# Kernel tuning notes

Measured on AMD Instinct MI355X. Metric: run time of the kernel, lower is better.

The kernel has to match this reference:

```python
"""Hybrid post-norm decoder trunk: DEPTH layers, each with a parallel-branch token-mixing sublayer
(short gated convolution | HGRN2 gated linear recurrence | 4-head memory cross-attention, merged by
per-channel sigmoid gates, then one output projection) followed by a squared-ReLU MLP sublayer, both with
DeepNorm post-LayerNorm residuals.

Inputs:  x (BATCH, SEQ, D_MODEL) float32, mem (BATCH, MEM_LEN, D_MODEL) float32, plus per-layer stacked params.
Output:  (BATCH, SEQ, D_MODEL).
"""
import jax, jax.numpy as jnp
from jax import lax
import numpy as np

D_MODEL = 1024
BATCH = 16
SEQ = 4096
DEPTH = 4

MEM_LEN = 256
CONV_WIDTH = 512
CONV_K = 3
HG_HEADS = 4
HG_F = 128
HG_I = 128
HG_QK = HG_HEADS * HG_F
HG_WIDTH = HG_HEADS * HG_I
HG_CHUNK = 32
MEM_HEADS = 4
MEM_HEAD_DIM = 128
MEM_WIDTH = MEM_HEADS * MEM_HEAD_DIM
N_BRANCH = 3
BRANCH_WIDTH = 512
D_FF = 4 * D_MODEL
ALPHA = (2.0 * DEPTH) ** 0.25
BETA = (8.0 * DEPTH) ** -0.25
LN_EPS = 1e-5
RMS_EPS = 1e-6
IN_SPLITS = (CONV_WIDTH, CONV_WIDTH, CONV_WIDTH, HG_QK, HG_QK, HG_WIDTH, HG_WIDTH, MEM_WIDTH, D_MODEL, D_MODEL, D_MODEL)
IN_COLS = sum(IN_SPLITS)


def _layer_norm(x, g, b):
    xf = x.astype(jnp.float32)
    mu = jnp.mean(xf, axis=-1, keepdims=True)
    var = jnp.mean(jnp.square(xf - mu), axis=-1, keepdims=True)
    y = (xf - mu) * lax.rsqrt(var + LN_EPS) * g.astype(jnp.float32) + b.astype(jnp.float32)
    return y.astype(x.dtype)


def _short_conv_mixer(gate_b, gate_c, h, conv_w):
    '''LFM2-style: B * conv3(C * h), causal depthwise width-3 convolution over positions.'''
    u = gate_c * h
    seq = u.shape[1]
    u_pad = jnp.pad(u, ((0, 0), (CONV_K - 1, 0), (0, 0)))
    y = u_pad[:, 0:seq] * conv_w[0]
    for tap in range(1, CONV_K):
        y = y + u_pad[:, tap:tap + seq] * conv_w[tap]
    return gate_b * y


def _hgrn2_mixer(q, f_logit, i, g, lb, norm_w):
    '''HGRN2 per head: f_t = lb + (1-lb) sigmoid(W_f x), S_t = diag(f_t) S_{t-1} + (1-f_t) i_t^T,
    o_t = S_t^T swish(q_t); per-head RMSNorm, output gate silu(g). Chunkwise form.'''
    bsz, seq, _ = q.shape
    n_chunk = seq // HG_CHUNK
    f32 = jnp.float32
    fl = f_logit.astype(f32)
    lb = lb.astype(f32)
    sig = jax.nn.sigmoid(fl)
    log_f = jnp.log(lb + (1.0 - lb) * sig)
    k = (1.0 - lb) * jax.nn.sigmoid(-fl)

    def to_chunks(t, d):
        return t.reshape(bsz, n_chunk, HG_CHUNK, HG_HEADS, d).transpose(0, 3, 1, 2, 4)

    qc = to_chunks(jax.nn.silu(q.astype(f32)), HG_F)
    kc = to_chunks(k, HG_F)
    vc = to_chunks(i.astype(f32), HG_I)
    bc = jnp.cumsum(to_chunks(log_f, HG_F), axis=3)
    b_ref = bc[:, :, :, HG_CHUNK // 2 - 1:HG_CHUNK // 2, :]
    b_last = bc[:, :, :, -1:, :]

    causal = jnp.tril(jnp.ones((HG_CHUNK, HG_CHUNK), dtype=bool))
    scores = jnp.einsum('bhntf,bhnsf->bhnts', qc * jnp.exp(bc - b_ref), kc * jnp.exp(b_ref - bc))
    scores = jnp.where(causal, scores, 0.0)
    o_intra = jnp.einsum('bhnts,bhnsv->bhntv', scores, vc)

    q_in = qc * jnp.exp(bc)
    k_out = kc * jnp.exp(b_last - bc)
    decay = jnp.exp(b_last[:, :, :, 0, :])

    def step(state, xs):
        q_n, k_n, v_n, dec_n = xs
        o_n = jnp.einsum('bhtf,bhfv->bhtv', q_n, state)
        state = dec_n[..., None] * state + jnp.einsum('bhsf,bhsv->bhfv', k_n, v_n)
        return state, o_n

    xs = (jnp.moveaxis(q_in, 2, 0), jnp.moveaxis(k_out, 2, 0), jnp.moveaxis(vc, 2, 0), jnp.moveaxis(decay, 2, 0))
    init = jnp.zeros((bsz, HG_HEADS, HG_F, HG_I), f32)
    _, o_inter = lax.scan(step, init, xs)
    o = o_intra + jnp.moveaxis(o_inter, 0, 2)

    o = o.transpose(0, 2, 3, 1, 4).reshape(bsz, seq, HG_HEADS, HG_I)
    o = o * lax.rsqrt(jnp.mean(o * o, axis=-1, keepdims=True) + RMS_EPS) * norm_w.astype(f32)
    o = o.reshape(bsz, seq, HG_WIDTH) * jax.nn.silu(g.astype(f32))
    return o.astype(q.dtype)


def _memory_attention(q, mem_k, mem_v):
    '''4-head cross-attention from every position into the fixed memory tokens.'''
    bsz, seq, _ = q.shape
    qh = q.reshape(bsz, seq, MEM_HEADS, MEM_HEAD_DIM)
    kh = mem_k.reshape(bsz, MEM_LEN, MEM_HEADS, MEM_HEAD_DIM)
    vh = mem_v.reshape(bsz, MEM_LEN, MEM_HEADS, MEM_HEAD_DIM)
    s = jnp.einsum('bthd,bmhd->bhtm', qh, kh).astype(jnp.float32) * (MEM_HEAD_DIM ** -0.5)
    p = jax.nn.softmax(s, axis=-1).astype(vh.dtype)
    o = jnp.einsum('bhtm,bmhd->bthd', p, vh)
    return o.reshape(bsz, seq, MEM_WIDTH)


def _hybrid_layer(x, mem, lb, w_in, conv_w, hg_norm_w, w_mem_k, w_mem_v, w_branch, b_gate, w_o,
                  ln1_g, ln1_b, w_up, w_down, ln2_g, ln2_b):
    bsz, seq, _ = x.shape
    proj = jnp.einsum('bsd,dc->bsc', x, w_in)
    split_idx = [int(v) for v in np.cumsum(IN_SPLITS)[:-1]]
    cb, cc, ch, hq, hf, hi, hg, mq, ga, gb, gc = jnp.split(proj, split_idx, axis=-1)

    y_a = _short_conv_mixer(cb, cc, ch, conv_w)
    y_b = _hgrn2_mixer(hq, hf, hi, hg, lb, hg_norm_w)
    y_c = _memory_attention(mq, jnp.einsum('bmd,dw->bmw', mem, w_mem_k), jnp.einsum('bmd,dw->bmw', mem, w_mem_v))

    b_ga, b_gb, b_gc = jnp.split(b_gate, N_BRANCH, axis=-1)
    merged = (jax.nn.sigmoid(ga + b_ga) * jnp.einsum('bsw,wd->bsd', y_a, w_branch[0])
              + jax.nn.sigmoid(gb + b_gb) * jnp.einsum('bsw,wd->bsd', y_b, w_branch[1])
              + jax.nn.sigmoid(gc + b_gc) * jnp.einsum('bsw,wd->bsd', y_c, w_branch[2]))
    mixed = jnp.einsum('bsd,de->bse', merged, w_o)
    x = _layer_norm(ALPHA * x + mixed, ln1_g, ln1_b)

    h = jnp.square(jax.nn.relu(jnp.einsum('bsd,df->bsf', x, w_up)))
    x = _layer_norm(ALPHA * x + jnp.einsum('bsf,fd->bsd', h, w_down), ln2_g, ln2_b)
    return x


def setup_inputs(seed: int = 0) -> dict:
    key = jax.random.key(seed)
    ks = jax.random.split(key, 20)
    nrm = jax.random.normal
    f32 = jnp.float32
    return {
        'x': nrm(ks[0], (BATCH, SEQ, D_MODEL), f32),
        'mem': nrm(ks[1], (BATCH, MEM_LEN, D_MODEL), f32),
        'lower_bounds': 0.02 * nrm(ks[2], (DEPTH, HG_QK), f32),
        'w_in': nrm(ks[3], (DEPTH, D_MODEL, IN_COLS), f32) * D_MODEL ** -0.5,
        'conv_w': nrm(ks[4], (DEPTH, CONV_K, CONV_WIDTH), f32) * CONV_K ** -0.5,
        'hg_norm_w': 1.0 + 0.02 * nrm(ks[5], (DEPTH, HG_I), f32),
        'w_mem_k': nrm(ks[6], (DEPTH, D_MODEL, MEM_WIDTH), f32) * D_MODEL ** -0.5,
        'w_mem_v': nrm(ks[7], (DEPTH, D_MODEL, MEM_WIDTH), f32) * (D_MODEL ** -0.5 * BETA),
        'w_branch': nrm(ks[8], (DEPTH, N_BRANCH, BRANCH_WIDTH, D_MODEL), f32) * (BRANCH_WIDTH ** -0.5 * BETA),
        'b_gate': 0.02 * nrm(ks[9], (DEPTH, N_BRANCH * D_MODEL), f32),
        'w_o': nrm(ks[10], (DEPTH, D_MODEL, D_MODEL), f32) * (D_MODEL ** -0.5 * BETA),
        'ln1_g': 1.0 + 0.02 * nrm(ks[11], (DEPTH, D_MODEL), f32),
        'ln1_b': 0.02 * nrm(ks[12], (DEPTH, D_MODEL), f32),
        'w_up': nrm(ks[13], (DEPTH, D_MODEL, D_FF), f32) * (D_MODEL ** -0.5 * BETA),
        'w_down': nrm(ks[14], (DEPTH, D_FF, D_MODEL), f32) * (D_FF ** -0.5 * BETA),
        'ln2_g': 1.0 + 0.02 * nrm(ks[15], (DEPTH, D_MODEL), f32),
        'ln2_b': 0.02 * nrm(ks[16], (DEPTH, D_MODEL), f32),
    }


def reference(x, mem, lower_bounds, w_in, conv_w, hg_norm_w, w_mem_k, w_mem_v, w_branch, b_gate, w_o,
              ln1_g, ln1_b, w_up, w_down, ln2_g, ln2_b):
    lb_soft = jax.nn.softmax(lower_bounds.astype(jnp.float32), axis=0)
    lb_all = jnp.cumsum(lb_soft, axis=0) - lb_soft[0:1]
    for layer in range(DEPTH):
        x = _hybrid_layer(x, mem, lb_all[layer], w_in[layer], conv_w[layer], hg_norm_w[layer],
                          w_mem_k[layer], w_mem_v[layer], w_branch[layer], b_gate[layer], w_o[layer],
                          ln1_g[layer], ln1_b[layer], w_up[layer], w_down[layer], ln2_g[layer], ln2_b[layer])
    return x
```

## Files before the change

kernel.hip:

```cpp
#include <hip/hip_runtime.h>
#include <hip/hip_cooperative_groups.h>
#include <cstdio>
#include <cstdint>
namespace cg = cooperative_groups;

#define LAS __attribute__((address_space(3)))
typedef unsigned short bf16_t;
typedef short bf16x8 __attribute__((ext_vector_type(8)));
typedef short s16x4 __attribute__((ext_vector_type(4)));
typedef float f32x4 __attribute__((ext_vector_type(4)));
typedef unsigned u32x4 __attribute__((ext_vector_type(4)));
typedef unsigned u32x2 __attribute__((ext_vector_type(2)));

constexpr int M = 65536, D = 1024, INC = 7168, FF = 4096, SEQ = 4096, NBATCH = 16, MEML = 256, DEPTH = 4;
constexpr int RC = 32768, NCH = M / RC, BPC = RC / SEQ;
constexpr int YW = 1536;
constexpr int C_CB = 0, C_CC = 512, C_CH = 1024, C_HQ = 1536, C_HF = 2048, C_HI = 2560, C_HG = 3072, C_MQ = 3584, C_G = 4096;
constexpr float ALPHA = 1.6817928305074292f, LN_EPS = 1e-5f, RMS_EPS = 1e-6f;
constexpr int HSEG = 256, NSEG = SEQ / HSEG;

constexpr size_t MiB = 1u << 20;
constexpr size_t WS_WIN = 0, WS_WKV = 56 * MiB, WS_WB = 64 * MiB, WS_WO = 76 * MiB, WS_WUP = 84 * MiB, WS_WDN = 116 * MiB;
constexpr size_t WS_XN = 148 * MiB, WS_MEMB = 276 * MiB, WS_MKV = 284 * MiB, WS_Y = 316 * MiB, WS_MG = 412 * MiB;
constexpr size_t WS_SLOC = 476 * MiB, WS_DLOC = 508 * MiB, WS_PROJ = 512 * MiB, WS_H = WS_PROJ, WS_END = 960 * MiB;
static_assert(WS_PROJ + (size_t)RC * INC * 2 <= WS_END && WS_H + (size_t)RC * FF * 2 <= WS_END, "ws map");
static_assert((size_t)BPC * 4 * NSEG * 128 * 128 * 4 <= WS_DLOC - WS_SLOC, "ws map");

constexpr int LDS_BYTES = 147456;

typedef float f32x2_t __attribute__((ext_vector_type(2))); typedef __bf16 bf16x2_t __attribute__((ext_vector_type(2)));
__device__ __forceinline__ unsigned cvt_pk_bf16_c(float lo, float hi) { f32x2_t v = {lo, hi}; bf16x2_t b = __builtin_convertvector(v, bf16x2_t); return __builtin_bit_cast(unsigned, b); }
__device__ __forceinline__ unsigned cvt_pk_bf16(float lo, float hi) { unsigned r; asm volatile("v_cvt_pk_bf16_f32 %0, %1, %2" : "=v"(r) : "v"(lo), "v"(hi)); return r; }
__device__ __forceinline__ unsigned short f2bf(float f) { return (unsigned short)(cvt_pk_bf16_c(f, 0.f) & 0xffffu); }
__device__ __forceinline__ float bf2f(unsigned short b) { return __uint_as_float((unsigned)b << 16); }
__device__ __forceinline__ float bflo(unsigned w) { return __uint_as_float(w << 16); }
__device__ __forceinline__ float bfhi(unsigned w) { return __uint_as_float(w & 0xffff0000u); }
__device__ __forceinline__ float sigmoidf_(float x) { return 1.0f / (1.0f + __expf(-x)); }
__device__ __forceinline__ float wave_sum(float v) {
#pragma unroll
    for (int o = 1; o < 64; o <<= 1) v += __shfl_xor(v, o);
    return v;
}
#define LDS_WAIT() asm volatile("s_waitcnt lgkmcnt(0)" ::: "memory")
__device__ __forceinline__ int opaque_tid() { int t = threadIdx.x; asm volatile("" : "+v"(t)); return t; }

namespace pg8 {
constexpr int BM = 256, BK = 64, HALF = 128, HTB = HALF * BK * 2, STAGE_BYTES = 8 * HTB, NXCD = 8, WGM = 8;
__device__ __forceinline__ int lds_byte(int r, int c) { const int st = (r >> 4) * 2 + (c >> 5), rr = r & 15, cc = c & 31, ob = rr * 64 + cc * 2; return st * 1024 + (ob ^ (((ob >> 9) & 1) << 5)); }
__device__ __forceinline__ void stage_rc(int b, int& R, int& C) { const int st = b / 1024, sb = b % 1024, swz = sb ^ (((sb >> 9) & 1) << 5); R = (st >> 1) * 16 + swz / 64; C = (st & 1) * 32 + (swz % 64) / 2; }
__device__ __forceinline__ int perm32(int rho) { const int n = rho >> 4, i = rho & 15; return 8 * (i >> 2) + 4 * n + (i & 3); }

struct Unit { int pm, pn, sub; };
struct Gemm { const bf16_t* A; const bf16_t* Bt; int lda, ldb, K; };

struct Order {
    int nM, nN, nwg, G, c, nsub;
    __device__ __forceinline__ void init(int nM_, int nN_, int G_, int c_, int nsub_) { nM = nM_; nN = nN_; nwg = nM * nN; G = G_; c = c_; nsub = nsub_; }
    __device__ __forceinline__ bool next(int i, Unit& u) const {
        const int ti = i / nsub; u.sub = i - ti * nsub;
        const long L = (long)ti * G + c; if (L >= nwg) return false;
        int wgid = (int)L; { const int q = nwg / NXCD, r = nwg % NXCD, xcd = wgid % NXCD, off = wgid / NXCD; wgid = (xcd < r ? xcd * (q + 1) : r * (q + 1) + (xcd - r) * q) + off; }
        const int nig = WGM * nN, gid = wgid / nig, fm = gid * WGM, gsz = (nM - fm) < WGM ? (nM - fm) : WGM;
        u.pm = fm + ((wgid % nig) % gsz); u.pn = (wgid % nig) / gsz; return true;
    }
};

template <int MODE> struct EpiStore {
    static constexpr bool PERM = true;
    bf16_t* O; int ldc; const float* bias;
    __device__ __forceinline__ bool keep(const Unit&) const { return false; }
    __device__ __forceinline__ void operator()(f32x4 (&acc)[2][2][4][2], const Unit& u, int wr, int wc, int fr, int fq) const {
        const int row0 = u.pm * BM + wr * 64 + fr; const int col0 = u.pn * BM + wc * 32 + 8 * fq;
        const bool gate = (MODE == 1) && (u.pn * BM >= C_G);
#pragma unroll
        for (int bj = 0; bj < 2; ++bj) {
            f32x4 b0 = (f32x4){0.f, 0.f, 0.f, 0.f}, b1 = b0;
            if (MODE == 1) { if (gate) { b0 = *(const f32x4*)(bias + col0 - C_G + bj * HALF); b1 = *(const f32x4*)(bias + col0 - C_G + bj * HALF + 4); } }
#pragma unroll
            for (int ai = 0; ai < 2; ++ai)
#pragma unroll
                for (int m = 0; m < 4; ++m) {
                    bf16_t* rowp = O + (size_t)(row0 + ai * HALF + m * 16) * ldc + col0 + bj * HALF;
                    f32x4 v0 = acc[ai][bj][m][0], v1 = acc[ai][bj][m][1];
                    if (MODE == 1) { if (gate) {
#pragma unroll
                        for (int j = 0; j < 4; ++j) { v0[j] = sigmoidf_(v0[j] + b0[j]); v1[j] = sigmoidf_(v1[j] + b1[j]); } } }
                    if (MODE == 2) {
#pragma unroll
                        for (int j = 0; j < 4; ++j) { const float a = fmaxf(v0[j], 0.f), b = fmaxf(v1[j], 0.f); v0[j] = a * a; v1[j] = b * b; } }
                    u32x4 w; w.x = cvt_pk_bf16(v0[0], v0[1]); w.y = cvt_pk_bf16(v0[2], v0[3]); w.z = cvt_pk_bf16(v1[0], v1[1]); w.w = cvt_pk_bf16(v1[2], v1[3]);
                    *(u32x4*)rowp = w;
                    asm volatile("" ::: "memory");
                }
        }
    }
};
struct EpiGate {
    static constexpr bool PERM = true;
    const bf16_t* P; bf16_t* O;
    __device__ __forceinline__ bool keep(const Unit& u) const { return u.sub < 2; }
    __device__ __forceinline__ void operator()(f32x4 (&acc)[2][2][4][2], const Unit& u, int wr, int wc, int fr, int fq) const {
        const int row0 = u.pm * BM + wr * 64 + fr; const int col0 = u.pn * BM + wc * 32 + 8 * fq;
        const bool last = (u.sub == 2);
#pragma unroll
        for (int ai = 0; ai < 2; ++ai)
#pragma unroll
            for (int m = 0; m < 4; ++m) {
                const size_t row = (size_t)(row0 + ai * HALF + m * 16);
#pragma unroll
                for (int bj = 0; bj < 2; ++bj) {
                    const bf16_t* gp = P + row * INC + C_G + u.sub * 1024 + col0 + bj * HALF;
                    const u32x4 ga = *(const u32x4*)gp;
                    float s[8] = {bflo(ga.x), bfhi(ga.x), bflo(ga.y), bfhi(ga.y), bflo(ga.z), bfhi(ga.z), bflo(ga.w), bfhi(ga.w)};
                    if (!last) {
                        const u32x4 gb = *(const u32x4*)(gp + 1024);
                        const float t[8] = {bflo(gb.x), bfhi(gb.x), bflo(gb.y), bfhi(gb.y), bflo(gb.z), bfhi(gb.z), bflo(gb.w), bfhi(gb.w)};
#pragma unroll
                        for (int j = 0; j < 8; ++j) s[j] = s[j] * __builtin_amdgcn_rcpf(fmaxf(t[j], 1e-30f));
                    }
                    f32x4 v0 = acc[ai][bj][m][0], v1 = acc[ai][bj][m][1];
#pragma unroll
                    for (int j = 0; j < 4; ++j) { v0[j] *= s[j]; v1[j] *= s[4 + j]; }
                    if (last) {
                        u32x4 w; w.x = cvt_pk_bf16(v0[0], v0[1]); w.y = cvt_pk_bf16(v0[2], v0[3]); w.z = cvt_pk_bf16(v1[0], v1[1]); w.w = cvt_pk_bf16(v1[2], v1[3]);
                        *(u32x4*)(O + row * D + col0 + bj * HALF) = w;
                    } else { acc[ai][bj][m][0] = v0; acc[ai][bj][m][1] = v1; }
                    asm volatile("" ::: "memory");
                }
            }
    }
};
struct EpiRes {
    static constexpr bool PERM = false;
    const float* base; float* out;
    __device__ __forceinline__ bool keep(const Unit&) const { return false; }
    __device__ __forceinline__ void operator()(f32x4 (&acc)[2][2][4][2], const Unit& u, int wr, int wc, int fr, int fq) const {
        const int row0 = u.pm * BM + wr * 64 + fr; const int col0 = u.pn * BM + wc * 32 + 4 * fq;
#pragma unroll
        for (int ai = 0; ai < 2; ++ai)
#pragma unroll
            for (int m = 0; m < 4; ++m) {
                const size_t off = (size_t)(row0 + ai * HALF + m * 16) * D + col0;
#pragma unroll
                for (int bj = 0; bj < 2; ++bj)
#pragma unroll
                    for (int n = 0; n < 2; ++n) { const f32x4 b = *(const f32x4*)(base + off + bj * HALF + n * 16); *(f32x4*)(out + off + bj * HALF + n * 16) = b * ALPHA + acc[ai][bj][m][n]; }
                asm volatile("" ::: "memory");
            }
    }
};

template <class Epi>
__device__ __forceinline__ void gemm_phase(LAS unsigned char* lds, const Gemm g, const Order& S, const Epi& E) {
    const int tid = opaque_tid(), wid = __builtin_amdgcn_readfirstlane(tid >> 6), lane = tid & 63, wr = wid >> 2, wc = wid & 3, fr = lane & 15, fq = lane >> 4;
    const int K = g.K, nt = K / BK;
    unsigned voffA[2], voffB[2];
#pragma unroll
    for (int i = 0; i < 2; ++i) { int R, C; stage_rc(tid * 16 + i * 8192, R, C); const int Rb = Epi::PERM ? ((R & ~31) + perm32(R & 31)) : R;
        voffA[i] = (unsigned)(R * g.lda + C) * 2u; voffB[i] = (unsigned)(Rb * g.ldb + C) * 2u; }
    const size_t kstep = (size_t)(BK * 2);
    const size_t hA = (size_t)HALF * g.lda * 2, hB = (size_t)HALF * g.ldb * 2, tA = 2 * hA, tB = 2 * hB;
    const unsigned ldsw = (unsigned)wid * 1024u;
    const int aoff = lds_byte(wr * 64 + fr, fq * 8), boff = lds_byte(wc * 32 + fr, fq * 8);
#define PG8_SA(b, h) (((b) * 2 + (h)) * HTB)
#define PG8_SB(b, h) ((4 + (b) * 2 + (h)) * HTB)
#define PG8_STAGE(bufoff, gbase, voff) do { _Pragma("unroll") for (int _i = 0; _i < 2; ++_i) \
        __builtin_amdgcn_global_load_lds((const unsigned*)((const char*)(gbase) + (voff)[_i]), (LAS unsigned*)(lds + (bufoff) + ldsw + _i * 8192), 16, 0, 0); } while (0)
#define PG8_LDA(dst, b, h) do { _Pragma("unroll") for (int m = 0; m < 4; ++m) _Pragma("unroll") for (int k = 0; k < 2; ++k) dst[m][k] = *(const LAS bf16x8*)(lds + PG8_SA(b, h) + aoff + m * 2048 + k * 1024); } while (0)
#define PG8_LDB(dst, b, h) do { _Pragma("unroll") for (int n = 0; n < 2; ++n) _Pragma("unroll") for (int k = 0; k < 2; ++k) dst[n][k] = *(const LAS bf16x8*)(lds + PG8_SB(b, h) + boff + n * 2048 + k * 1024); } while (0)
#define PG8_MMA(ai, bj, At, Bt) do { __builtin_amdgcn_s_setprio(1); _Pragma("unroll") for (int m = 0; m < 4; ++m) _Pragma("unroll") for (int n = 0; n < 2; ++n) _Pragma("unroll") for (int k = 0; k < 2; ++k) \
        acc[ai][bj][m][n] = __builtin_amdgcn_mfma_f32_16x16x32_bf16(Bt[n][k], At[m][k], acc[ai][bj][m][n], 0, 0, 0); __builtin_amdgcn_s_setprio(0); } while (0)
#define PG8_WAIT_V(n) asm volatile("s_waitcnt vmcnt(" #n ")" ::: "memory")
#define PG8_WAIT_L(n) asm volatile("s_waitcnt lgkmcnt(" #n ")" ::: "memory")
#define PG8_BAR __builtin_amdgcn_s_barrier()
#define PG8_SCHED __builtin_amdgcn_sched_barrier(0)
#define PG8_UA(u) ((const char*)g.A + (size_t)(u).pm * tA + (size_t)(u).sub * K * 2)
#define PG8_UB(u) ((const char*)g.Bt + (size_t)(u).pn * tB + (size_t)(u).sub * K * 2)
    Unit cur, nxt; int ui = 0;
    if (!S.next(0, cur)) return;
    f32x4 acc[2][2][4][2];
#pragma unroll
    for (int a = 0; a < 2; ++a)
#pragma unroll
        for (int b = 0; b < 2; ++b)
#pragma unroll
            for (int m = 0; m < 4; ++m)
#pragma unroll
                for (int n = 0; n < 2; ++n) acc[a][b][m][n] = (f32x4){0.f, 0.f, 0.f, 0.f};
    bf16x8 At[4][2], B0[2][2], B1[2][2];
    const char* cA = PG8_UA(cur); const char* cB = PG8_UB(cur);
    PG8_STAGE(PG8_SB(0, 0), cB, voffB); PG8_STAGE(PG8_SB(0, 1), cB + hB, voffB); PG8_STAGE(PG8_SA(0, 0), cA, voffA); PG8_STAGE(PG8_SA(0, 1), cA + hA, voffA);
    if (wr == 1) PG8_BAR;
    PG8_WAIT_V(2); PG8_BAR;
    PG8_STAGE(PG8_SB(1, 0), cB + kstep, voffB); PG8_STAGE(PG8_SA(1, 0), cA + kstep, voffA); PG8_STAGE(PG8_SB(1, 1), cB + hB + kstep, voffB);
    PG8_WAIT_V(6); PG8_BAR;
    for (;;) {
        const bool has_next = S.next(ui + 1, nxt);
        const char* nA = has_next ? PG8_UA(nxt) : cA; const char* nB = has_next ? PG8_UB(nxt) : cB;
        for (int t = 0; t < nt; t += 2) {
            const bool last = (t == nt - 2);
            const char* a1 = cA + (size_t)(t + 1) * kstep;
            const char* a2 = last ? nA : cA + (size_t)(t + 2) * kstep; const char* b2 = last ? nB : cB + (size_t)(t + 2) * kstep;
            const char* a3 = a2 + kstep; const char* b3 = b2 + kstep;
            PG8_LDB(B0, 0, 0); PG8_LDB(B1, 0, 1); PG8_SCHED; PG8_LDA(At, 0, 0); PG8_STAGE(PG8_SA(1, 1), a1 + hA, voffA);
            PG8_WAIT_V(8); PG8_WAIT_L(0); PG8_BAR; PG8_MMA(0, 0, At, B0); PG8_MMA(0, 1, At, B1); PG8_BAR; PG8_SCHED;
            PG8_LDA(At, 0, 1); PG8_STAGE(PG8_SB(0, 0), b2, voffB); PG8_STAGE(PG8_SB(0, 1), b2 + hB, voffB); PG8_STAGE(PG8_SA(0, 0), a2, voffA);
            PG8_WAIT_V(8); PG8_WAIT_L(0); PG8_BAR; PG8_MMA(1, 0, At, B0); PG8_MMA(1, 1, At, B1); PG8_BAR; PG8_SCHED;
            PG8_LDB(B0, 1, 0); PG8_LDB(B1, 1, 1); PG8_SCHED; PG8_LDA(At, 1, 0); PG8_STAGE(PG8_SA(0, 1), a2 + hA, voffA);
            PG8_WAIT_V(8); PG8_WAIT_L(0); PG8_BAR; PG8_MMA(0, 0, At, B0); PG8_MMA(0, 1, At, B1); PG8_BAR; PG8_SCHED;
            PG8_LDA(At, 1, 1); PG8_STAGE(PG8_SB(1, 0), b3, voffB); PG8_STAGE(PG8_SB(1, 1), b3 + hB, voffB); PG8_STAGE(PG8_SA(1, 0), a3, voffA);
            PG8_WAIT_V(8); PG8_WAIT_L(0); PG8_BAR; PG8_MMA(1, 0, At, B0); PG8_MMA(1, 1, At, B1); PG8_BAR; PG8_SCHED;
        }
        if (wr == 0) PG8_BAR;
        E(acc, cur, wr, wc, fr, fq);
        if (!has_next) break;
        if (!E.keep(cur)) {
#pragma unroll
            for (int a = 0; a < 2; ++a)
#pragma unroll
                for (int b = 0; b < 2; ++b)
#pragma unroll
                    for (int m = 0; m < 4; ++m)
#pragma unroll
                        for (int n = 0; n < 2; ++n) acc[a][b][m][n] = (f32x4){0.f, 0.f, 0.f, 0.f};
        }
        cur = nxt; cA = nA; cB = nB; ++ui;
        if (wr == 1) PG8_BAR;
    }
    PG8_WAIT_V(0);
    PG8_BAR;
#undef PG8_SA
#undef PG8_SB
#undef PG8_STAGE
#undef PG8_LDA
#undef PG8_LDB
#undef PG8_MMA
#undef PG8_WAIT_V
#undef PG8_WAIT_L
#undef PG8_BAR
#undef PG8_SCHED
#undef PG8_UA
#undef PG8_UB
}
}

__device__ __forceinline__ void transpose_item(const float* W, int N, bf16_t* WT, int ldt, int row_off, int koff, LAS float* scr, int item, int lane) {
    const int nblk = N / 32, kb = item / nblk, nb = item % nblk, k0 = 64 * kb, n0 = 32 * nb;
#pragma unroll 8
    for (int i = 0; i < 32; ++i) { const int kk = 2 * i + (lane >> 5); scr[kk * 33 + (lane & 31)] = W[(size_t)(k0 + kk) * N + n0 + (lane & 31)]; }
    LDS_WAIT(); asm volatile("" ::: "memory");
    const int c = lane & 7;
#pragma unroll
    for (int j = 0; j < 4; ++j) { const int n = (lane >> 3) + 8 * j; const LAS float* s = scr + (8 * c) * 33 + n;
        u32x4 o; o.x = cvt_pk_bf16(s[0 * 33], s[1 * 33]); o.y = cvt_pk_bf16(s[2 * 33], s[3 * 33]); o.z = cvt_pk_bf16(s[4 * 33], s[5 * 33]); o.w = cvt_pk_bf16(s[6 * 33], s[7 * 33]);
        *(u32x4*)(WT + (size_t)(row_off + n0 + n) * ldt + koff + k0 + 8 * c) = o; }
    LDS_WAIT(); asm volatile("" ::: "memory");
}
__device__ __forceinline__ void transpose_matrix(const float* W, int K, int N, bf16_t* WT, int ldt, int row_off, int koff, LAS float* scr, int gw, int NGW, int lane) {
    const int nitems = (K / 64) * (N / 32);
    for (int it = gw; it < nitems; it += NGW) transpose_item(W, N, WT, ldt, row_off, koff, scr, it, lane);
}
__device__ __forceinline__ void convert_rows(const float* src, bf16_t* dst, size_t n, int gtid, int gthreads) {
    for (size_t i = (size_t)gtid * 8; i < n; i += (size_t)gthreads * 8) {
        const f32x4 a = *(const f32x4*)(src + i), b = *(const f32x4*)(src + i + 4);
        u32x4 o; o.x = cvt_pk_bf16(a[0], a[1]); o.y = cvt_pk_bf16(a[2], a[3]); o.z = cvt_pk_bf16(b[0], b[1]); o.w = cvt_pk_bf16(b[2], b[3]);
        *(u32x4*)(dst + i) = o;
    }
}

__device__ __forceinline__ void ln_rows(float* io, bf16_t* xn, const float* gam, const float* bet, int nrows, int gw, int NGW, int lane) {
    f32x4 gv[4], bv[4];
#pragma unroll
    for (int j = 0; j < 4; ++j) { gv[j] = *(const f32x4*)(gam + 4 * lane + 256 * j); bv[j] = *(const f32x4*)(bet + 4 * lane + 256 * j); }
    for (int r = gw; r < nrows; r += NGW) {
        f32x4* xr = (f32x4*)(io + (size_t)r * D) + lane;
        f32x4 v[4]; float s = 0.f;
#pragma unroll
        for (int j = 0; j < 4; ++j) { v[j] = xr[64 * j]; s += (v[j][0] + v[j][1]) + (v[j][2] + v[j][3]); }
        const float mean = wave_sum(s) * (1.f / D); float s2 = 0.f;
#pragma unroll
        for (int j = 0; j < 4; ++j) { v[j] = v[j] - mean; s2 += (v[j][0] * v[j][0] + v[j][1] * v[j][1]) + (v[j][2] * v[j][2] + v[j][3] * v[j][3]); }
        const float rstd = 1.f / sqrtf(wave_sum(s2) * (1.f / D) + LN_EPS);
        u32x2* o8 = (u32x2*)(xn + (size_t)r * D) + lane;
#pragma unroll
        for (int j = 0; j < 4; ++j) { const f32x4 y = v[j] * rstd * gv[j] + bv[j]; xr[64 * j] = y; u32x2 w; w.x = cvt_pk_bf16(y[0], y[1]); w.y = cvt_pk_bf16(y[2], y[3]); o8[64 * j] = w; }
    }
}

__device__ __forceinline__ void conv_phase(const bf16_t* P, bf16_t* Y, const float* cw  , int gtid, int gthreads) {
    constexpr int RUN = 16;
    const int nwork = (RC / RUN) * 64;
    for (int wi = gtid; wi < nwork; wi += gthreads) {
        const int cg8 = wi & 63, run = wi >> 6, c0 = cg8 * 8, r0 = run * RUN;
        float w0[8], w1[8], w2[8];
#pragma unroll
        for (int j = 0; j < 8; ++j) { w0[j] = cw[c0 + j]; w1[j] = cw[512 + c0 + j]; w2[j] = cw[1024 + c0 + j]; }
        float um2[8], um1[8];
        const bool head = (r0 % SEQ) == 0;
#pragma unroll
        for (int j = 0; j < 8; ++j) { um2[j] = 0.f; um1[j] = 0.f; }
        if (!head) {
            const u32x4 c2 = *(const u32x4*)(P + (size_t)(r0 - 2) * INC + C_CC + c0), h2 = *(const u32x4*)(P + (size_t)(r0 - 2) * INC + C_CH + c0);
            const u32x4 c1 = *(const u32x4*)(P + (size_t)(r0 - 1) * INC + C_CC + c0), h1 = *(const u32x4*)(P + (size_t)(r0 - 1) * INC + C_CH + c0);
#pragma unroll
            for (int q = 0; q < 4; ++q) { um2[2 * q] = bflo(c2[q]) * bflo(h2[q]); um2[2 * q + 1] = bfhi(c2[q]) * bfhi(h2[q]); um1[2 * q] = bflo(c1[q]) * bflo(h1[q]); um1[2 * q + 1] = bfhi(c1[q]) * bfhi(h1[q]); }
        }
        for (int t = 0; t < RUN; ++t) {
            const size_t r = (size_t)(r0 + t);
            const u32x4 cc = *(const u32x4*)(P + r * INC + C_CC + c0), ch = *(const u32x4*)(P + r * INC + C_CH + c0), cb = *(const u32x4*)(P + r * INC + C_CB + c0);
            float u[8], y[8];
#pragma unroll
            for (int q = 0; q < 4; ++q) { u[2 * q] = bflo(cc[q]) * bflo(ch[q]); u[2 * q + 1] = bfhi(cc[q]) * bfhi(ch[q]); }
#pragma unroll
            for (int q = 0; q < 4; ++q) { y[2 * q] = bflo(cb[q]) * (w0[2 * q] * um2[2 * q] + w1[2 * q] * um1[2 * q] + w2[2 * q] * u[2 * q]);
                                          y[2 * q + 1] = bfhi(cb[q]) * (w0[2 * q + 1] * um2[2 * q + 1] + w1[2 * q + 1] * um1[2 * q + 1] + w2[2 * q + 1] * u[2 * q + 1]); }
            u32x4 o; o.x = cvt_pk_bf16(y[0], y[1]); o.y = cvt_pk_bf16(y[2], y[3]); o.z = cvt_pk_bf16(y[4], y[5]); o.w = cvt_pk_bf16(y[6], y[7]);
            *(u32x4*)(Y + r * YW + c0) = o;
#pragma unroll
            for (int j = 0; j < 8; ++j) { um2[j] = um1[j]; um1[j] = u[j]; }
        }
    }
}

constexpr int AT_KP = 136, AT_VP = 264, AT_VOFF = 256 * AT_KP * 2;
static_assert(AT_VOFF + 128 * AT_VP * 2 <= LDS_BYTES, "attention LDS");
__device__ __forceinline__ void attn_unit(LAS unsigned char* lds, const bf16_t* P, const bf16_t* MKV  , bf16_t* Y, int chunk, int unit) {
    const int tid = opaque_tid(), w = tid >> 6, lane = tid & 63, c = lane & 15, g = lane >> 4;
    const int qt = unit & 15, h = (unit >> 4) & 3, bl = unit >> 6, b = chunk * BPC + bl;
    LAS bf16_t* KS = (LAS bf16_t*)lds; LAS bf16_t* VT = (LAS bf16_t*)(lds + AT_VOFF);
    __syncthreads();
#pragma unroll
    for (int i = 0; i < 8; ++i) {
        const int key = tid & 255, chn = (tid >> 8) + 2 * i;
        const bf16_t* src = MKV + (size_t)(b * MEML + key) * 4096 + h * 128 + chn * 8;
        const u32x4 kv = *(const u32x4*)src; const u32x4 vv = *(const u32x4*)(src + 512);
        *(LAS u32x4*)(KS + key * AT_KP + chn * 8) = kv;
#pragma unroll
        for (int q = 0; q < 4; ++q) { VT[(chn * 8 + 2 * q) * AT_VP + key] = (bf16_t)(vv[q] & 0xffffu); VT[(chn * 8 + 2 * q + 1) * AT_VP + key] = (bf16_t)(vv[q] >> 16); }
    }
    __syncthreads();
    const float scale = 0.08838834764831845f;
#pragma unroll 1
    for (int pass = 0; pass < 2; ++pass) {
        const size_t qrow0 = (size_t)bl * SEQ + qt * 256 + w * 32 + pass * 16;
        bf16x8 qb[4];
#pragma unroll
        for (int ks = 0; ks < 4; ++ks) qb[ks] = *(const bf16x8*)(P + (qrow0 + c) * INC + C_MQ + h * 128 + ks * 32 + g * 8);
        f32x4 sc[16];
#pragma unroll
        for (int kt = 0; kt < 16; ++kt) {
            sc[kt] = (f32x4){0.f, 0.f, 0.f, 0.f};
#pragma unroll
            for (int ks = 0; ks < 4; ++ks) { const bf16x8 ka = *(const LAS bf16x8*)(KS + (kt * 16 + c) * AT_KP + ks * 32 + g * 8); sc[kt] = __builtin_amdgcn_mfma_f32_16x16x32_bf16(ka, qb[ks], sc[kt], 0, 0, 0); }
            if (kt & 1) asm volatile("" ::: "memory");
        }
        float mx = -3.0e38f;
#pragma unroll
        for (int kt = 0; kt < 16; ++kt) mx = fmaxf(mx, fmaxf(fmaxf(sc[kt][0], sc[kt][1]), fmaxf(sc[kt][2], sc[kt][3])));
        mx = fmaxf(mx, __shfl_xor(mx, 16)); mx = fmaxf(mx, __shfl_xor(mx, 32));
        float sum = 0.f;
#pragma unroll
        for (int kt = 0; kt < 16; ++kt)
#pragma unroll
            for (int r = 0; r < 4; ++r) { const float p = __expf((sc[kt][r] - mx) * scale); sc[kt][r] = p; sum += p; }
        sum += __shfl_xor(sum, 16); sum += __shfl_xor(sum, 32);
        const float rs = 1.0f / sum;
        bf16x8 pa[8];
#pragma unroll
        for (int k2 = 0; k2 < 8; ++k2) {
            u32x4 wv; wv.x = cvt_pk_bf16_c(sc[2 * k2][0] * rs, sc[2 * k2][1] * rs); wv.y = cvt_pk_bf16_c(sc[2 * k2][2] * rs, sc[2 * k2][3] * rs);
            wv.z = cvt_pk_bf16_c(sc[2 * k2 + 1][0] * rs, sc[2 * k2 + 1][1] * rs); wv.w = cvt_pk_bf16_c(sc[2 * k2 + 1][2] * rs, sc[2 * k2 + 1][3] * rs);
            pa[k2] = __builtin_bit_cast(bf16x8, wv);
        }
#pragma unroll
        for (int dt = 0; dt < 8; ++dt) {
            f32x4 o = (f32x4){0.f, 0.f, 0.f, 0.f};
#pragma unroll
            for (int k2 = 0; k2 < 8; ++k2) {
                const s16x4 lo = *(const LAS s16x4*)(VT + (dt * 16 + c) * AT_VP + k2 * 32 + 4 * g), hi = *(const LAS s16x4*)(VT + (dt * 16 + c) * AT_VP + k2 * 32 + 16 + 4 * g);
                const bf16x8 vb = (bf16x8){lo[0], lo[1], lo[2], lo[3], hi[0], hi[1], hi[2], hi[3]};
                o = __builtin_amdgcn_mfma_f32_16x16x32_bf16(pa[k2], vb, o, 0, 0, 0);
            }
#pragma unroll
            for (int r = 0; r < 4; ++r) Y[(qrow0 + 4 * g + r) * YW + 1024 + h * 128 + dt * 16 + c] = f2bf(o[r]);
            asm volatile("" ::: "memory");
        }
    }
}

constexpr int HG_QA = 0, HG_KB = 8704, HG_KBT = 17408, HG_VT = 27648, HG_TOT = 37888, HG_SREF = 39936, HG_SLAST = 40448, HG_SSQ = 40960, HG_P = 136, HG_TP = 40;
template <bool OUT>
__device__ __forceinline__ void hgrn_item(LAS unsigned char* lds, const bf16_t* P, bf16_t* Y, float* Sloc, float* Dloc, const float* lbraw, const float* normw, int layer, int item) {
    const int tid = opaque_tid(), w = tid >> 6, lane = tid & 63, c = lane & 15, g = lane >> 4;
    const int seg = item & (NSEG - 1), h = (item >> 4) & 3, bl = item >> 6;
    const int f = tid & 127, tg = tid >> 7;
    LAS bf16_t* QA = (LAS bf16_t*)(lds + HG_QA); LAS bf16_t* KB = (LAS bf16_t*)(lds + HG_KB); LAS bf16_t* KBT = (LAS bf16_t*)(lds + HG_KBT); LAS bf16_t* VT = (LAS bf16_t*)(lds + HG_VT);
    LAS float* TOT = (LAS float*)(lds + HG_TOT); LAS float* SREF = (LAS float*)(lds + HG_SREF); LAS float* SLAST = (LAS float*)(lds + HG_SLAST); LAS float* SSQ = (LAS float*)(lds + HG_SSQ);
    float lb;
    { const int chn = h * 128 + f; const float l0 = lbraw[chn], l1 = lbraw[512 + chn], l2 = lbraw[1024 + chn], l3 = lbraw[1536 + chn];
      const float mx = fmaxf(fmaxf(l0, l1), fmaxf(l2, l3)); const float e0 = __expf(l0 - mx), e1 = __expf(l1 - mx), e2 = __expf(l2 - mx), e3 = __expf(l3 - mx);
      const float inv = 1.0f / (e0 + e1 + e2 + e3);
      lb = (layer == 0) ? 0.f : ((layer == 1) ? e1 : ((layer == 2) ? (e1 + e2) : (e1 + e2 + e3))) * inv; }
    const float oml = 1.0f - lb;
    f32x4 S[8];
#pragma unroll
    for (int ft = 0; ft < 8; ++ft) S[ft] = (f32x4){0.f, 0.f, 0.f, 0.f};
    const int ibase = (bl * 4 + h) * NSEG;
    if (OUT) {
        for (int m = 0; m < seg; ++m) {
            const float* sl = Sloc + (size_t)(ibase + m) * 16384; const float* dl = Dloc + (size_t)(ibase + m) * 128;
#pragma unroll
            for (int ft = 0; ft < 8; ++ft) { const f32x4 dd = *(const f32x4*)(dl + 16 * ft + 4 * g);
#pragma unroll
                for (int j = 0; j < 4; ++j) S[ft][j] = S[ft][j] * dd[j] + sl[(size_t)(16 * ft + 4 * g + j) * 128 + 16 * w + c]; }
        }
    }
    const size_t row0 = (size_t)bl * SEQ + (size_t)seg * HSEG;
    float btot = 0.f;
    __syncthreads();
#pragma unroll 1
    for (int ck = 0; ck < HSEG / 32; ++ck) {
        const size_t rb = row0 + ck * 32 + tg * 8;
        float cs[8], qs[8], kk[8]; unsigned short vraw[8];
#pragma unroll
        for (int e = 0; e < 8; ++e) {
            const bf16_t* pr = P + (rb + e) * INC + h * 128 + f;
            float fl = bf2f(pr[C_HF]); const float qv = bf2f(pr[C_HQ]); vraw[e] = pr[C_HI];
            fl = fminf(fmaxf(fl, -30.f), 30.f);
            const float ex = __expf(-fl), sg = 1.0f / (1.0f + ex);
            cs[e] = __logf(lb + oml * sg); kk[e] = oml * ex * sg; qs[e] = qv * sigmoidf_(qv);
        }
#pragma unroll
        for (int e = 1; e < 8; ++e) cs[e] += cs[e - 1];
        TOT[tg * 128 + f] = cs[7];
        __syncthreads();
        const float t0 = TOT[f], t1 = TOT[128 + f], t2 = TOT[256 + f], t3 = TOT[384 + f];
        const float off = (tg > 0 ? t0 : 0.f) + (tg > 1 ? t1 : 0.f) + (tg > 2 ? t2 : 0.f);
        const float bref = t0 + t1, blast = (t0 + t1) + (t2 + t3);
        btot += blast;
        unsigned short kbr[8];
#pragma unroll
        for (int e = 0; e < 8; ++e) {
            const float bc = off + cs[e];
            const float qa = qs[e] * __expf(bc - bref), kb = kk[e] * __expf(bref - bc);
            QA[(tg * 8 + e) * HG_P + f] = f2bf(qa); kbr[e] = f2bf(kb); KB[(tg * 8 + e) * HG_P + f] = kbr[e];
        }
        { u32x4 wv; wv.x = kbr[0] | ((unsigned)kbr[1] << 16); wv.y = kbr[2] | ((unsigned)kbr[3] << 16); wv.z = kbr[4] | ((unsigned)kbr[5] << 16); wv.w = kbr[6] | ((unsigned)kbr[7] << 16);
          *(LAS u32x4*)(KBT + f * HG_TP + tg * 8) = wv;
          u32x4 vv; vv.x = vraw[0] | ((unsigned)vraw[1] << 16); vv.y = vraw[2] | ((unsigned)vraw[3] << 16); vv.z = vraw[4] | ((unsigned)vraw[5] << 16); vv.w = vraw[6] | ((unsigned)vraw[7] << 16);
          *(LAS u32x4*)(VT + f * HG_TP + tg * 8) = vv; }
        if (tg == 0) { SREF[f] = __expf(bref); SLAST[f] = __expf(blast - bref); }
        __syncthreads();
#pragma unroll
        for (int ft = 0; ft < 8; ++ft) { const f32x4 sr = *(const LAS f32x4*)(SREF + 16 * ft + 4 * g); S[ft] = S[ft] * sr; }
        f32x4 O0 = (f32x4){0.f, 0.f, 0.f, 0.f}, O1 = O0;
        if (OUT) {
            f32x4 sc00 = (f32x4){0.f, 0.f, 0.f, 0.f}, sc01 = sc00, sc11 = sc00;
#pragma unroll
            for (int ks = 0; ks < 4; ++ks) {
                const bf16x8 kb0 = *(const LAS bf16x8*)(KB + c * HG_P + ks * 32 + g * 8), kb1 = *(const LAS bf16x8*)(KB + (16 + c) * HG_P + ks * 32 + g * 8);
                const bf16x8 qa0 = *(const LAS bf16x8*)(QA + c * HG_P + ks * 32 + g * 8), qa1 = *(const LAS bf16x8*)(QA + (16 + c) * HG_P + ks * 32 + g * 8);
                sc00 = __builtin_amdgcn_mfma_f32_16x16x32_bf16(kb0, qa0, sc00, 0, 0, 0);
                sc01 = __builtin_amdgcn_mfma_f32_16x16x32_bf16(kb0, qa1, sc01, 0, 0, 0);
                sc11 = __builtin_amdgcn_mfma_f32_16x16x32_bf16(kb1, qa1, sc11, 0, 0, 0);
            }
#pragma unroll
            for (int r = 0; r < 4; ++r) { if (4 * g + r > c) { sc00[r] = 0.f; sc11[r] = 0.f; } }
            u32x4 p0w, p1w;
            p0w.x = cvt_pk_bf16_c(sc00[0], sc00[1]); p0w.y = cvt_pk_bf16_c(sc00[2], sc00[3]); p0w.z = 0u; p0w.w = 0u;
            p1w.x = cvt_pk_bf16_c(sc01[0], sc01[1]); p1w.y = cvt_pk_bf16_c(sc01[2], sc01[3]); p1w.z = cvt_pk_bf16_c(sc11[0], sc11[1]); p1w.w = cvt_pk_bf16_c(sc11[2], sc11[3]);
            const s16x4 vlo = *(const LAS s16x4*)(VT + (16 * w + c) * HG_TP + 4 * g), vhi = *(const LAS s16x4*)(VT + (16 * w + c) * HG_TP + 16 + 4 * g);
            const bf16x8 vb = (bf16x8){vlo[0], vlo[1], vlo[2], vlo[3], vhi[0], vhi[1], vhi[2], vhi[3]};
            O0 = __builtin_amdgcn_mfma_f32_16x16x32_bf16(__builtin_bit_cast(bf16x8, p0w), vb, O0, 0, 0, 0);
            O1 = __builtin_amdgcn_mfma_f32_16x16x32_bf16(__builtin_bit_cast(bf16x8, p1w), vb, O1, 0, 0, 0);
#pragma unroll
            for (int ks = 0; ks < 4; ++ks) {
                const s16x4 q0l = *(const LAS s16x4*)(QA + c * HG_P + ks * 32 + 4 * g), q0h = *(const LAS s16x4*)(QA + c * HG_P + ks * 32 + 16 + 4 * g);
                const s16x4 q1l = *(const LAS s16x4*)(QA + (16 + c) * HG_P + ks * 32 + 4 * g), q1h = *(const LAS s16x4*)(QA + (16 + c) * HG_P + ks * 32 + 16 + 4 * g);
                const bf16x8 qa0 = (bf16x8){q0l[0], q0l[1], q0l[2], q0l[3], q0h[0], q0h[1], q0h[2], q0h[3]};
                const bf16x8 qa1 = (bf16x8){q1l[0], q1l[1], q1l[2], q1l[3], q1h[0], q1h[1], q1h[2], q1h[3]};
                u32x4 sw; sw.x = cvt_pk_bf16_c(S[2 * ks][0], S[2 * ks][1]); sw.y = cvt_pk_bf16_c(S[2 * ks][2], S[2 * ks][3]); sw.z = cvt_pk_bf16_c(S[2 * ks + 1][0], S[2 * ks + 1][1]); sw.w = cvt_pk_bf16_c(S[2 * ks + 1][2], S[2 * ks + 1][3]);
                const bf16x8 sb = __builtin_bit_cast(bf16x8, sw);
                O0 = __builtin_amdgcn_mfma_f32_16x16x32_bf16(qa0, sb, O0, 0, 0, 0);
                O1 = __builtin_amdgcn_mfma_f32_16x16x32_bf16(qa1, sb, O1, 0, 0, 0);
            }
        }
        { const bf16x8 vb2 = *(const LAS bf16x8*)(VT + (16 * w + c) * HG_TP + 8 * g);
#pragma unroll
          for (int ft = 0; ft < 8; ++ft) {
              const bf16x8 ka = *(const LAS bf16x8*)(KBT + (16 * ft + c) * HG_TP + 8 * g);
              S[ft] = __builtin_amdgcn_mfma_f32_16x16x32_bf16(ka, vb2, S[ft], 0, 0, 0);
              const f32x4 sl = *(const LAS f32x4*)(SLAST + 16 * ft + 4 * g); S[ft] = S[ft] * sl;
          } }
        if (OUT) {
            float q0[4], q1[4];
#pragma unroll
            for (int r = 0; r < 4; ++r) { q0[r] = O0[r] * O0[r]; q1[r] = O1[r] * O1[r]; }
#pragma unroll
            for (int o = 1; o < 16; o <<= 1)
#pragma unroll
                for (int r = 0; r < 4; ++r) { q0[r] += __shfl_xor(q0[r], o); q1[r] += __shfl_xor(q1[r], o); }
            if (c == 0) {
#pragma unroll
                for (int r = 0; r < 4; ++r) { SSQ[w * 32 + 4 * g + r] = q0[r]; SSQ[w * 32 + 16 + 4 * g + r] = q1[r]; } }
            __syncthreads();
            const int v = 16 * w + c; const float nw = normw[v];
#pragma unroll
            for (int tt = 0; tt < 2; ++tt)
#pragma unroll
                for (int r = 0; r < 4; ++r) {
                    const int t = 16 * tt + 4 * g + r; float tot = 0.f;
#pragma unroll
                    for (int ww = 0; ww < 8; ++ww) tot += SSQ[ww * 32 + t];
                    const float rinv = 1.0f / sqrtf(tot * (1.0f / 128.0f) + RMS_EPS);
                    const size_t row = row0 + ck * 32 + t;
                    const float gv = bf2f(P[row * INC + C_HG + h * 128 + v]);
                    const float ov = (tt == 0 ? O0[r] : O1[r]) * rinv * nw * (gv * sigmoidf_(gv));
                    Y[row * YW + 512 + h * 128 + v] = f2bf(ov);
                }
        }
    }
    if (!OUT) {
        float* sl = Sloc + (size_t)(ibase + seg) * 16384;
#pragma unroll
        for (int ft = 0; ft < 8; ++ft)
#pragma unroll
            for (int j = 0; j < 4; ++j) sl[(size_t)(16 * ft + 4 * g + j) * 128 + 16 * w + c] = S[ft][j];
        if (tg == 0) Dloc[(size_t)(ibase + seg) * 128 + f] = __expf(btot);
    }
    __syncthreads();
}

struct Args { const float* in[17]; float* out; unsigned char* ws; int coop, ph; };
__global__ void __launch_bounds__(512, 2) mega_fwd(Args args) {
    extern __shared__ __attribute__((aligned(16))) unsigned char lds_raw[];
    LAS unsigned char* lds = (LAS unsigned char*)lds_raw;
    cg::grid_group grid = cg::this_grid();
    const int G = gridDim.x, bx = blockIdx.x, NGW = G * 8, gthreads = G * 512;
#define PH_VARS const int tid = opaque_tid(), lane = tid & 63, wave = __builtin_amdgcn_readfirstlane(tid >> 6), gw = bx * 8 + wave, gtid = bx * 512 + tid; (void)lane; (void)gw; (void)gtid
    const float *x = args.in[0], *mem = args.in[1], *lbraw = args.in[2], *w_in = args.in[3], *conv_w = args.in[4], *hg_norm_w = args.in[5], *w_mem_k = args.in[6], *w_mem_v = args.in[7],
                *w_branch = args.in[8], *b_gate = args.in[9], *w_o = args.in[10], *ln1_g = args.in[11], *ln1_b = args.in[12], *w_up = args.in[13], *w_down = args.in[14], *ln2_g = args.in[15], *ln2_b = args.in[16];
    unsigned char* ws = args.ws; float* out = args.out;
    bf16_t *WinT = (bf16_t*)(ws + WS_WIN), *WkvT = (bf16_t*)(ws + WS_WKV), *WbT = (bf16_t*)(ws + WS_WB), *WoT = (bf16_t*)(ws + WS_WO), *WupT = (bf16_t*)(ws + WS_WUP), *WdnT = (bf16_t*)(ws + WS_WDN);
    bf16_t *XN = (bf16_t*)(ws + WS_XN), *MEMB = (bf16_t*)(ws + WS_MEMB), *MKV = (bf16_t*)(ws + WS_MKV), *Y = (bf16_t*)(ws + WS_Y), *MG = (bf16_t*)(ws + WS_MG), *PROJ = (bf16_t*)(ws + WS_PROJ), *HB = (bf16_t*)(ws + WS_H);
    float *Sloc = (float*)(ws + WS_SLOC), *Dloc = (float*)(ws + WS_DLOC);
    int pid = 0;
#define PHASE_IF if (args.coop || pid == args.ph)
#define PHASE_END do { if (args.coop) grid.sync(); ++pid; } while (0)

    PHASE_IF {
        PH_VARS;
        LAS float* scr = (LAS float*)(lds + wave * 16384);
        for (int l = 0; l < DEPTH; ++l) {
            transpose_matrix(w_in + (size_t)l * D * INC, D, INC, WinT + (size_t)l * INC * D, D, 0, 0, scr, gw, NGW, lane);
            transpose_matrix(w_mem_k + (size_t)l * D * 512, D, 512, WkvT, D, l * 1024, 0, scr, gw, NGW, lane);
            transpose_matrix(w_mem_v + (size_t)l * D * 512, D, 512, WkvT, D, l * 1024 + 512, 0, scr, gw, NGW, lane);
            for (int j = 0; j < 3; ++j) transpose_matrix(w_branch + ((size_t)l * 3 + j) * 512 * D, 512, D, WbT + (size_t)l * D * YW, YW, 0, j * 512, scr, gw, NGW, lane);
            transpose_matrix(w_o + (size_t)l * D * D, D, D, WoT + (size_t)l * D * D, D, 0, 0, scr, gw, NGW, lane);
            transpose_matrix(w_up + (size_t)l * D * FF, D, FF, WupT + (size_t)l * FF * D, D, 0, 0, scr, gw, NGW, lane);
            transpose_matrix(w_down + (size_t)l * FF * D, FF, D, WdnT + (size_t)l * D * FF, FF, 0, 0, scr, gw, NGW, lane);
        }
        convert_rows(x, XN, (size_t)M * D, gtid, gthreads);
        convert_rows(mem, MEMB, (size_t)NBATCH * MEML * D, gtid, gthreads);
        __syncthreads();
    }
    PHASE_END;
    PHASE_IF {
        pg8::Gemm gm{MEMB, WkvT, D, D, D}; pg8::Order S; S.init(16, 16, G, bx, 1);
        pg8::EpiStore<0> E{MKV, 4096, nullptr};

#ifndef NO_G_MKV
                pg8::gemm_phase(lds, gm, S, E);
#endif

    }
    PHASE_END;
    for (int l = 0; l < DEPTH; ++l) {
        for (int ch = 0; ch < NCH; ++ch) {
            const size_t crow = (size_t)ch * RC;
            PHASE_IF {
                pg8::Gemm gm{XN + crow * D, WinT + (size_t)l * INC * D, D, D, D}; pg8::Order S; S.init(RC / 256, INC / 256, G, bx, 1);
                pg8::EpiStore<1> E{PROJ, INC, b_gate + (size_t)l * 3 * D};

#ifndef NO_G_INP
                pg8::gemm_phase(lds, gm, S, E);
#endif

            }
            PHASE_END;
            PHASE_IF {
                #ifndef NO_HG1
                for (int it = bx; it < BPC * 4 * NSEG; it += G) hgrn_item<false>(lds, PROJ, Y, Sloc, Dloc, lbraw, hg_norm_w + l * 128, l, it);
#endif
#ifndef NO_ATT
                for (int u = bx; u < BPC * 4 * 16; u += G) attn_unit(lds, PROJ, MKV + l * 1024, Y, ch, u);
#endif
#ifndef NO_CONV
                { PH_VARS; conv_phase(PROJ, Y, conv_w + (size_t)l * 3 * 512, gtid, gthreads); }
#endif
                __syncthreads();
            }
            PHASE_END;
            PHASE_IF {
#ifndef NO_HG3
                for (int it = bx; it < BPC * 4 * NSEG; it += G) hgrn_item<true>(lds, PROJ, Y, Sloc, Dloc, lbraw, hg_norm_w + l * 128, l, it);
#endif
            }
            PHASE_END;
            PHASE_IF {
                pg8::Gemm gm{Y, WbT + (size_t)l * D * YW, YW, YW, 512}; pg8::Order S; S.init(RC / 256, D / 256, G, bx, 3);
                pg8::EpiGate E{PROJ, MG};

#ifndef NO_G_BR
                pg8::gemm_phase(lds, gm, S, E);
#endif

            }
            PHASE_END;
            PHASE_IF {
                pg8::Gemm gm{MG, WoT + (size_t)l * D * D, D, D, D}; pg8::Order S; S.init(RC / 256, D / 256, G, bx, 1);
                pg8::EpiRes E{(l == 0 ? x : out) + crow * D, out + crow * D};

#ifndef NO_G_WO
                pg8::gemm_phase(lds, gm, S, E);
#endif

            }
            PHASE_END;
            PHASE_IF { PH_VARS; ln_rows(out + crow * D, XN + crow * D, ln1_g + l * D, ln1_b + l * D, RC, gw, NGW, lane); }
            PHASE_END;
            PHASE_IF {
                pg8::Gemm gm{XN + crow * D, WupT + (size_t)l * FF * D, D, D, D}; pg8::Order S; S.init(RC / 256, FF / 256, G, bx, 1);
                pg8::EpiStore<2> E{HB, FF, nullptr};

#ifndef NO_G_UP
                pg8::gemm_phase(lds, gm, S, E);
#endif

            }
            PHASE_END;
            PHASE_IF {
                pg8::Gemm gm{HB, WdnT + (size_t)l * D * FF, FF, FF, FF}; pg8::Order S; S.init(RC / 256, D / 256, G, bx, 1);
                pg8::EpiRes E{out + crow * D, out + crow * D};

#ifndef NO_G_DN
                pg8::gemm_phase(lds, gm, S, E);
#endif

            }
            PHASE_END;
            PHASE_IF { PH_VARS; ln_rows(out + crow * D, XN + crow * D, ln2_g + l * D, ln2_b + l * D, RC, gw, NGW, lane); }
            PHASE_END;
        }
    }
}

constexpr int N_PHASES = 2 + DEPTH * NCH * 10;

extern "C" void kernel_launch(void* const* d_in, const int* in_sizes, int n_in, void* d_out, int out_size, void* d_ws, size_t ws_size, hipStream_t stream) {
    static int grid = 0;
    if (grid == 0) {
        if (n_in != 17 || in_sizes[0] != M * D || out_size != M * D || ws_size < WS_END) { fprintf(stderr, "kernel_launch: unexpected shapes / workspace (n_in %d, ws %zu, need %zu)\n", n_in, ws_size, (size_t)WS_END); grid = -1; return; }
        int dev = 0, cus = 0, per_cu = 0;
        if (hipGetDevice(&dev) != hipSuccess || hipDeviceGetAttribute(&cus, hipDeviceAttributeMultiprocessorCount, dev) != hipSuccess) { grid = -1; return; }
        if (hipFuncSetAttribute((const void*)mega_fwd, hipFuncAttributeMaxDynamicSharedMemorySize, LDS_BYTES) != hipSuccess) { fprintf(stderr, "kernel_launch: hipFuncSetAttribute failed\n"); grid = -1; return; }
        if (hipOccupancyMaxActiveBlocksPerMultiprocessor(&per_cu, (const void*)mega_fwd, 512, LDS_BYTES) != hipSuccess || per_cu < 1) { fprintf(stderr, "kernel_launch: occupancy query says %d\n", per_cu); per_cu = 1; }
        (void)hipGetLastError();
        grid = cus * 1;
    }
    if (grid < 0) return;
    Args a{};
    for (int i = 0; i < 17; ++i) a.in[i] = (const float*)d_in[i];
    a.out = (float*)d_out; a.ws = (unsigned char*)d_ws; a.coop = 1; a.ph = 0;
    void* kargs[] = {&a};
    hipError_t e = hipLaunchCooperativeKernel((const void*)mega_fwd, dim3(grid), dim3(512), kargs, LDS_BYTES, stream);
    if (e != hipSuccess) fprintf(stderr, "kernel_launch: cooperative launch failed: %s (grid %d)\n", hipGetErrorString(e), grid);
}
```

Before: 17.10 ms.

## Replace cooperative grid.sync with hierarchical per-XCD atomic barrier

```diff
diff --git a/kernel.hip b/kernel.hip
--- a/kernel.hip
+++ b/kernel.hip
@@ -22,8 +22,8 @@
 constexpr size_t MiB = 1u << 20;
 constexpr size_t WS_WIN = 0, WS_WKV = 56 * MiB, WS_WB = 64 * MiB, WS_WO = 76 * MiB, WS_WUP = 84 * MiB, WS_WDN = 116 * MiB;
 constexpr size_t WS_XN = 148 * MiB, WS_MEMB = 276 * MiB, WS_MKV = 284 * MiB, WS_Y = 316 * MiB, WS_MG = 412 * MiB;
-constexpr size_t WS_SLOC = 476 * MiB, WS_DLOC = 508 * MiB, WS_PROJ = 512 * MiB, WS_H = WS_PROJ, WS_END = 960 * MiB;
-static_assert(WS_PROJ + (size_t)RC * INC * 2 <= WS_END && WS_H + (size_t)RC * FF * 2 <= WS_END, "ws map");
+constexpr size_t WS_SLOC = 476 * MiB, WS_DLOC = 508 * MiB, WS_PROJ = 512 * MiB, WS_H = WS_PROJ, WS_CTL = 960 * MiB, WS_END = 961 * MiB;
+static_assert(WS_PROJ + (size_t)RC * INC * 2 <= WS_CTL && WS_H + (size_t)RC * FF * 2 <= WS_CTL, "ws map");
 static_assert((size_t)BPC * 4 * NSEG * 128 * 128 * 4 <= WS_DLOC - WS_SLOC, "ws map");
 
 constexpr int LDS_BYTES = 147456;
@@ -531,6 +531,68 @@
     __syncthreads();
 }
 
+
+#define XB_TMO      128
+#define XB_XCNT(j)  (256  + 64 * (j))
+#define XB_XSUB(j)  (1280 + 64 * (j))
+#define XB_XGEN(j)  (2304 + 64 * (j))
+#define XB_TOP      3328
+#define XB_TOPGEN   3392
+#define XCD_BAR_WORDS 3456
+#define XB_SPIN_CAP (1u << 20)
+__device__ __forceinline__ unsigned xb_ld(unsigned* p)              { return __hip_atomic_load(p, __ATOMIC_RELAXED, __HIP_MEMORY_SCOPE_AGENT); }
+__device__ __forceinline__ unsigned xb_add(unsigned* p, unsigned v) { return __hip_atomic_fetch_add(p, v, __ATOMIC_RELAXED, __HIP_MEMORY_SCOPE_AGENT); }
+__device__ __forceinline__ unsigned xb_xcc_id() { return (unsigned)__builtin_amdgcn_s_getreg((3 << 11) | 20) & 0xFu; }
+#define XB_SPIN(cond, bar) do { unsigned _sp = 0; while (cond) { __builtin_amdgcn_s_sleep(1); \
+    if ((++_sp & 255u) == 0u) { if (xb_ld(&(bar)[XB_TMO])) break; if (_sp > XB_SPIN_CAP) { atomicAdd(&(bar)[XB_TMO], 1u); break; } } } } while (0)
+struct XcdBarrier { unsigned* bar; unsigned x; volatile LAS unsigned* st; };
+__device__ __forceinline__ XcdBarrier xcd_barrier_post(unsigned* bar, volatile LAS unsigned* st) {
+    XcdBarrier b; b.bar = bar; b.x = xb_xcc_id(); b.st = st;
+    if (threadIdx.x == 0) (void)xb_add(&bar[XB_XCNT(b.x)], 1u);
+    return b;
+}
+__device__ __forceinline__ void xcd_barrier_complete(unsigned* bar, unsigned x, unsigned& nloc, unsigned& nx) {
+    const unsigned G = gridDim.x * gridDim.y * gridDim.z;
+    unsigned sum, cnt, mine, sp = 0u;
+    for (;;) {
+        sum = 0u; cnt = 0u; mine = 0u;
+#pragma unroll
+        for (unsigned j = 0; j < 16; ++j) { const unsigned c = xb_ld(&bar[XB_XCNT(j)]); sum += c; cnt += (c > 0u) ? 1u : 0u; mine = (j == x) ? c : mine; }
+        if (sum == G) break;
+        __builtin_amdgcn_s_sleep(1);
+        if ((++sp & 255u) == 0u) { if (xb_ld(&bar[XB_TMO])) break; if (sp > XB_SPIN_CAP) { atomicAdd(&bar[XB_TMO], 1u); break; } }
+    }
+    nloc = mine > 0u ? mine : 1u; nx = cnt > 0u ? cnt : 1u;
+}
+__device__ __forceinline__ void xcd_barrier(const XcdBarrier& b) {
+    asm volatile("s_waitcnt vmcnt(0)" ::: "memory");
+    __syncthreads();
+    if (threadIdx.x == 0) {
+        unsigned* bar = b.bar;
+        __builtin_amdgcn_s_waitcnt(0);
+        unsigned nloc = b.st[0], nx = b.st[1];
+        if (nloc == 0u) { xcd_barrier_complete(bar, b.x, nloc, nx); b.st[0] = nloc; b.st[1] = nx; }
+        const unsigned old = xb_add(&bar[XB_XSUB(b.x)], 1u);
+        const unsigned gen = old / nloc;
+        if (old + 1u == (gen + 1u) * nloc) {
+            __builtin_amdgcn_fence(__ATOMIC_RELEASE, "agent");
+            asm volatile("s_waitcnt vmcnt(0)" ::: "memory");
+            const unsigned og = xb_add(&bar[XB_TOP], 1u);
+            const unsigned tg = og / nx;
+            if (og + 1u == (tg + 1u) * nx) xb_add(&bar[XB_TOPGEN], 1u);
+            else XB_SPIN(xb_ld(&bar[XB_TOPGEN]) == tg, bar);
+            __builtin_amdgcn_fence(__ATOMIC_ACQUIRE, "agent");
+            xb_add(&bar[XB_XGEN(b.x)], 1u);
+            asm volatile("s_waitcnt vmcnt(0)" ::: "memory");
+        } else {
+            XB_SPIN(xb_ld(&bar[XB_XGEN(b.x)]) == gen, bar);
+            __builtin_amdgcn_fence(__ATOMIC_ACQUIRE, "agent");
+            asm volatile("s_waitcnt vmcnt(0)" ::: "memory");
+        }
+    }
+    __syncthreads();
+}
+
 struct Args { const float* in[17]; float* out; unsigned char* ws; int coop, ph; };
 __global__ void __launch_bounds__(512, 2) mega_fwd(Args args) {
     extern __shared__ __attribute__((aligned(16))) unsigned char lds_raw[];
@@ -545,8 +607,15 @@
     bf16_t *XN = (bf16_t*)(ws + WS_XN), *MEMB = (bf16_t*)(ws + WS_MEMB), *MKV = (bf16_t*)(ws + WS_MKV), *Y = (bf16_t*)(ws + WS_Y), *MG = (bf16_t*)(ws + WS_MG), *PROJ = (bf16_t*)(ws + WS_PROJ), *HB = (bf16_t*)(ws + WS_H);
     float *Sloc = (float*)(ws + WS_SLOC), *Dloc = (float*)(ws + WS_DLOC);
     int pid = 0;
+    unsigned* barw = (unsigned*)(ws + WS_CTL);
+    volatile LAS unsigned* MISC = (volatile LAS unsigned*)(lds + LDS_BYTES - 64);
+    if (threadIdx.x < 2) MISC[threadIdx.x] = 0u;
+    if (bx == 0) { for (int i = threadIdx.x; i < XCD_BAR_WORDS; i += 512) __hip_atomic_store(barw + i, 0u, __ATOMIC_RELAXED, __HIP_MEMORY_SCOPE_AGENT); }
+    __syncthreads();
+    grid.sync();
+    const XcdBarrier xbar = xcd_barrier_post(barw, MISC);
 #define PHASE_IF if (args.coop || pid == args.ph)
-#define PHASE_END do { if (args.coop) grid.sync(); ++pid; } while (0)
+#define PHASE_END do { if (args.coop) xcd_barrier(xbar); ++pid; } while (0)
 
     PHASE_IF {
         PH_VARS;
```

Measured after the change: 15.54 ms. 9.1% less time.
